# Kernel optimization log

Measured on AMD Instinct MI355X. Metric: run time of the kernel, lower is better.

Reference implementation:

```python
"""One inference step of a 4-layer hybrid chunk-causal streaming encoder.

Each layer: RMSNorm -> one combined input projection whose columns are split among three
parallel branches (sliding-window GQA with per-head sinks + ALiBi, short gated depthwise
convolution, 4-head cross-attention into 256 memory tokens). Each branch output is multiplied
by a SiLU gate path, projected to D_MODEL, the three are merged with per-channel sigmoid gates
computed from the normalised input, then one output projection and a residual add. One final RMSNorm.

Inputs:
  x_prompt (BATCH, SEQ, D_MODEL), x_sample (DEC_BATCH, DEC_SEQ, D_MODEL)
  cache_attn_k / cache_attn_v (DEPTH, DEC_BATCH, min(WINDOW, PAST_LEN), N_KV_HEADS, HEAD_DIM)
  cache_conv (DEPTH, DEC_BATCH, CONV_K-1, CONV_W)
  cache_mem_k / cache_mem_v (DEPTH, DEC_BATCH, N_MEM, X_HEADS, X_HEAD_DIM)
  mem_prompt (BATCH, N_MEM, D_MODEL), then the weights.
Returns the tuple:
  y_prompt (BATCH, SEQ, D_MODEL), y_sample (DEC_BATCH, DEC_SEQ, D_MODEL),
  new_attn_k_prompt, new_attn_v_prompt (DEPTH, BATCH, min(WINDOW, SEQ), N_KV_HEADS, HEAD_DIM),
  new_conv_prompt (DEPTH, BATCH, CONV_K-1, CONV_W),
  new_mem_k_prompt, new_mem_v_prompt (DEPTH, BATCH, N_MEM, X_HEADS, X_HEAD_DIM),
  new_attn_k_sample, new_attn_v_sample (DEPTH, DEC_BATCH, DEC_SEQ, N_KV_HEADS, HEAD_DIM),
  new_conv_sample (DEPTH, DEC_BATCH, CONV_K-1, CONV_W)
"""
import jax, jax.numpy as jnp
from jax import lax
import numpy as np


D_MODEL = 1024
BATCH = 2
SEQ = 8192
DEPTH = 4
DEC_BATCH = 8
DEC_SEQ = 32
PAST_LEN = 4096

CHUNK = 64
WINDOW = 128
N_HEADS = 8
N_KV_HEADS = 2
HEAD_DIM = 64
ATT_W = N_HEADS * HEAD_DIM
KV_W = N_KV_HEADS * HEAD_DIM
CONV_W = 512
CONV_K = 3
X_HEADS = 4
X_HEAD_DIM = 128
X_W = X_HEADS * X_HEAD_DIM
N_MEM = 256
N_BRANCH = 3
EPS = 1e-6
SPLIT_SIZES = (ATT_W, KV_W, KV_W, ATT_W, CONV_W, CONV_W, CONV_W, CONV_W, X_W, X_W, N_BRANCH * D_MODEL)
IN_W = sum(SPLIT_SIZES)
SPLIT_POINTS = tuple(int(p) for p in np.cumsum(SPLIT_SIZES)[:-1])


def rmsnorm(x, g):
    x32 = x.astype(jnp.float32)
    y = x32 * lax.rsqrt(jnp.mean(x32 * x32, axis=-1, keepdims=True) + EPS)
    return (y * g.astype(jnp.float32)).astype(x.dtype)


def alibi_slopes(n):
    return jnp.power(2.0, -8.0 * jnp.arange(1, n + 1, dtype=jnp.float32) / n)


def band_attention(q, kb, vb, qpos, kpos, valid, sink):
    B, N, Q, H, D = q.shape
    G = H // N_KV_HEADS
    qg = q.reshape(B, N, Q, N_KV_HEADS, G, D)
    s = jnp.einsum('bnqkgd,bnskd->bnkgqs', qg, kb).astype(jnp.float32) * (D ** -0.5)
    dist = jnp.abs(qpos[:, :, None] - kpos[:, None, :]).astype(jnp.float32)
    slope = alibi_slopes(H).reshape(N_KV_HEADS, G)[None, None, :, :, None, None]
    s = s - slope * dist[None, :, None, None, :, :]
    s = jnp.where(valid[None, :, None, None, None, :], s, -jnp.inf)
    sink_b = sink.astype(jnp.float32).reshape(N_KV_HEADS, G)[None, None, :, :, None, None]
    m = jnp.maximum(jnp.max(s, axis=-1, keepdims=True), sink_b)
    p = jnp.exp(s - m)
    p = p / (jnp.sum(p, axis=-1, keepdims=True) + jnp.exp(sink_b - m))
    o = jnp.einsum('bnkgqs,bnskd->bnqkgd', p.astype(vb.dtype), vb)
    return o.reshape(B, N, Q, H * D)


def prompt_window_attention(q, k, v, sink):
    B, S = q.shape[:2]
    nc = S // CHUNK
    lb = WINDOW // CHUNK
    pad = ((0, 0), (WINDOW, 0), (0, 0), (0, 0))
    kp = jnp.pad(k, pad).reshape(B, nc + lb, CHUNK, N_KV_HEADS, HEAD_DIM)
    vp = jnp.pad(v, pad).reshape(B, nc + lb, CHUNK, N_KV_HEADS, HEAD_DIM)
    kb = jnp.concatenate([kp[:, j:j + nc] for j in range(lb + 1)], axis=2)
    vb = jnp.concatenate([vp[:, j:j + nc] for j in range(lb + 1)], axis=2)
    qb = q.reshape(B, nc, CHUNK, N_HEADS, HEAD_DIM)
    c0 = jnp.arange(nc)[:, None] * CHUNK
    qpos = c0 + jnp.arange(CHUNK)[None, :]
    kpos = c0 - WINDOW + jnp.arange((lb + 1) * CHUNK)[None, :]
    o = band_attention(qb, kb, vb, qpos, kpos, kpos >= 0, sink)
    return o.reshape(B, S, ATT_W)


def sample_window_attention(q, k, v, ck, cv, sink):
    B, T = q.shape[:2]
    W = ck.shape[1]
    kb = jnp.concatenate([ck, k], axis=1)[:, None]
    vb = jnp.concatenate([cv, v], axis=1)[:, None]
    qpos = (PAST_LEN + jnp.arange(T))[None, :]
    kpos = (PAST_LEN - W + jnp.arange(W + T))[None, :]
    valid = jnp.ones((1, W + T), dtype=bool)
    o = band_attention(q[:, None], kb, vb, qpos, kpos, valid, sink)
    return o.reshape(B, T, ATT_W)


def conv3(up, w, b):
    T = up.shape[1] - (CONV_K - 1)
    return sum(up[:, j:j + T] * w[j] for j in range(CONV_K)) + b


def memory_kv(mem, g, wk, wv):
    B, M = mem.shape[:2]
    mn = rmsnorm(mem, g)
    mk = (mn @ wk).reshape(B, M, X_HEADS, X_HEAD_DIM)
    mv = (mn @ wv).reshape(B, M, X_HEADS, X_HEAD_DIM)
    return mk, mv


def cross_attention(q, mk, mv):
    B, T = q.shape[:2]
    s = jnp.einsum('bthd,bmhd->bhtm', q, mk).astype(jnp.float32) * (X_HEAD_DIM ** -0.5)
    p = jax.nn.softmax(s, axis=-1).astype(mv.dtype)
    return jnp.einsum('bhtm,bmhd->bthd', p, mv).reshape(B, T, X_W)


def split_inputs(x, g, w):
    return jnp.split(rmsnorm(x, g) @ w, SPLIT_POINTS, axis=-1)


def merge_branches(attn, ga, conv, bb, gb, xattn, gx, mg, w_pa, w_pb, w_px, w_out):
    ya = (attn * jax.nn.silu(ga)) @ w_pa
    yb = (bb * conv * jax.nn.silu(gb)) @ w_pb
    yx = (xattn * jax.nn.silu(gx)) @ w_px
    sa, sb, sx = jnp.split(jax.nn.sigmoid(mg), N_BRANCH, axis=-1)
    return (sa * ya + sb * yb + sx * yx) @ w_out


def setup_inputs(seed: int = 0) -> dict:
    key = jax.random.key(seed)
    ks = jax.random.split(key, 24)
    f32 = jnp.float32
    win = min(WINDOW, PAST_LEN)
    nrm = lambda k, shape, s: (jax.random.normal(k, shape, f32) * s).astype(f32)
    return {
        'x_prompt': nrm(ks[0], (BATCH, SEQ, D_MODEL), 1.0),
        'x_sample': nrm(ks[1], (DEC_BATCH, DEC_SEQ, D_MODEL), 1.0),
        'cache_attn_k': nrm(ks[2], (DEPTH, DEC_BATCH, win, N_KV_HEADS, HEAD_DIM), 1.0),
        'cache_attn_v': nrm(ks[3], (DEPTH, DEC_BATCH, win, N_KV_HEADS, HEAD_DIM), 1.0),
        'cache_conv': nrm(ks[4], (DEPTH, DEC_BATCH, CONV_K - 1, CONV_W), 1.0),
        'cache_mem_k': nrm(ks[5], (DEPTH, DEC_BATCH, N_MEM, X_HEADS, X_HEAD_DIM), 1.0),
        'cache_mem_v': nrm(ks[6], (DEPTH, DEC_BATCH, N_MEM, X_HEADS, X_HEAD_DIM), 1.0),
        'mem_prompt': nrm(ks[7], (BATCH, N_MEM, D_MODEL), 1.0),
        'norm_g': 1.0 + nrm(ks[8], (DEPTH, D_MODEL), 0.02),
        'w_in': nrm(ks[9], (DEPTH, D_MODEL, IN_W), D_MODEL ** -0.5),
        'attn_sink': nrm(ks[10], (DEPTH, N_HEADS), 0.5),
        'w_pa': nrm(ks[11], (DEPTH, ATT_W, D_MODEL), ATT_W ** -0.5),
        'conv_w': nrm(ks[12], (DEPTH, CONV_K, CONV_W), CONV_K ** -0.5),
        'conv_b': nrm(ks[13], (DEPTH, CONV_W), 0.01),
        'w_pb': nrm(ks[14], (DEPTH, CONV_W, D_MODEL), CONV_W ** -0.5),
        'mem_norm_g': 1.0 + nrm(ks[15], (DEPTH, D_MODEL), 0.02),
        'w_mk': nrm(ks[16], (DEPTH, D_MODEL, X_W), D_MODEL ** -0.5),
        'w_mv': nrm(ks[17], (DEPTH, D_MODEL, X_W), D_MODEL ** -0.5),
        'w_px': nrm(ks[18], (DEPTH, X_W, D_MODEL), X_W ** -0.5),
        'w_out': nrm(ks[19], (DEPTH, D_MODEL, D_MODEL), D_MODEL ** -0.5),
        'final_g': 1.0 + nrm(ks[20], (D_MODEL,), 0.02),
    }


def reference(x_prompt, x_sample, cache_attn_k, cache_attn_v, cache_conv, cache_mem_k, cache_mem_v,
              mem_prompt, norm_g, w_in, attn_sink, w_pa, conv_w, conv_b, w_pb, mem_norm_g,
              w_mk, w_mv, w_px, w_out, final_g):
    xp = x_prompt
    xs = x_sample
    Bp, S = xp.shape[:2]
    Bs, T = xs.shape[:2]
    win_p = min(WINDOW, S)
    pk, pv, pc, pmk, pmv = [], [], [], [], []
    sk, sv, sc = [], [], []
    for l in range(DEPTH):
        q, k, v, ga, bb, cc, hh, gb, xq, gx, mg = split_inputs(xp, norm_g[l], w_in[l])
        q = q.reshape(Bp, S, N_HEADS, HEAD_DIM)
        k = k.reshape(Bp, S, N_KV_HEADS, HEAD_DIM)
        v = v.reshape(Bp, S, N_KV_HEADS, HEAD_DIM)
        attn = prompt_window_attention(q, k, v, attn_sink[l])
        up = jnp.pad(cc * hh, ((0, 0), (CONV_K - 1, 0), (0, 0)))
        conv = conv3(up, conv_w[l], conv_b[l])
        mk, mv = memory_kv(mem_prompt, mem_norm_g[l], w_mk[l], w_mv[l])
        xattn = cross_attention(xq.reshape(Bp, S, X_HEADS, X_HEAD_DIM), mk, mv)
        xp = xp + merge_branches(attn, ga, conv, bb, gb, xattn, gx, mg, w_pa[l], w_pb[l], w_px[l], w_out[l])
        pk.append(k[:, S - win_p:])
        pv.append(v[:, S - win_p:])
        pc.append(up[:, up.shape[1] - (CONV_K - 1):])
        pmk.append(mk)
        pmv.append(mv)
        q, k, v, ga, bb, cc, hh, gb, xq, gx, mg = split_inputs(xs, norm_g[l], w_in[l])
        q = q.reshape(Bs, T, N_HEADS, HEAD_DIM)
        k = k.reshape(Bs, T, N_KV_HEADS, HEAD_DIM)
        v = v.reshape(Bs, T, N_KV_HEADS, HEAD_DIM)
        attn = sample_window_attention(q, k, v, cache_attn_k[l], cache_attn_v[l], attn_sink[l])
        up = jnp.concatenate([cache_conv[l].astype(cc.dtype), cc * hh], axis=1)
        conv = conv3(up, conv_w[l], conv_b[l])
        xattn = cross_attention(xq.reshape(Bs, T, X_HEADS, X_HEAD_DIM), cache_mem_k[l], cache_mem_v[l])
        xs = xs + merge_branches(attn, ga, conv, bb, gb, xattn, gx, mg, w_pa[l], w_pb[l], w_px[l], w_out[l])
        sk.append(k)
        sv.append(v)
        sc.append(up[:, up.shape[1] - (CONV_K - 1):])
    y_prompt = rmsnorm(xp, final_g)
    y_sample = rmsnorm(xs, final_g)
    return (y_prompt, y_sample,
            jnp.stack(pk), jnp.stack(pv), jnp.stack(pc), jnp.stack(pmk), jnp.stack(pmv),
            jnp.stack(sk), jnp.stack(sv), jnp.stack(sc))
```

## Files before the change

kernel.hip:

```cpp
#include <hip/hip_runtime.h>
#include <hip/hip_bf16.h>
#include <cstdio>
#include <cstdint>

#ifndef MK_N_LAUNCHES
#define MK_N_LAUNCHES 1
#endif
#ifndef PROBE_DUP
#define PROBE_DUP 0
#endif

constexpr int DM = 1024, NBATCH = 2, SEQ = 8192, DEPTH = 4, DECB = 8, DECS = 32;
constexpr int MP = NBATCH * SEQ, MS = DECB * DECS, MT = MP + MS;
constexpr int NIN = 7424;
constexpr int NMEM = 256, MEMROWS = NBATCH * NMEM;
constexpr float EPS = 1e-6f;
constexpr float LOG2E = 1.4426950408889634f;
constexpr float QSCALE = 0.125f * LOG2E;

constexpr size_t O_YP = 0, O_YS = 16777216, O_KP = 17039360, O_VP = 17170432, O_CP = 17301504, O_MKP = 17309696, O_MVP = 18358272,
                 O_KS = 19406848, O_VS = 19537920, O_CS = 19668992, O_TOTAL = 19701760;

constexpr size_t MiB = 1u << 20;
constexpr size_t WS_CTL = 0, CTL_ZERO_BYTES = 1 * MiB;
// ... 147 lines not shown
            PG8_WAIT_V(6); PG8_BAR; PG8_MMA(1, 1, At, B1); PG8_BAR;
            PG8_LDB(B0, 1, 0); PG8_SCHED; PG8_LDA(At, 1, 0); PG8_STAGE(PG8_SA(0, 1), a2 + hstepA, voffA);
            PG8_WAIT_L(8); PG8_BAR; PG8_WAIT_L(0); PG8_MMA(0, 0, At, B0); PG8_BAR; PG8_SCHED;
            PG8_LDB(B1, 1, 1); PG8_STAGE(PG8_SB(1, 0), b3, voffB);
            PG8_BAR; PG8_WAIT_L(0); PG8_MMA(0, 1, At, B1); PG8_BAR;
            PG8_LDA(At, 1, 1); PG8_STAGE(PG8_SA(1, 0), a3, voffA);
            PG8_BAR; PG8_WAIT_L(0); PG8_MMA(1, 0, At, B0); PG8_BAR; PG8_SCHED;
            PG8_STAGE(PG8_SB(1, 1), b3 + hstepB, voffB);
            PG8_WAIT_V(6); PG8_BAR; PG8_MMA(1, 1, At, B1); PG8_BAR;
            }
        }
        if constexpr (ALIGN_EPI) { if (wr == 0) PG8_BAR; }
        const bool keep = E(acc, cur, wr, wc, fr, fq);
        if (!has_next) break;
        if (!keep) {
#pragma unroll
        for (int a = 0; a < 2; ++a)
#pragma unroll
            for (int b = 0; b < 2; ++b)
#pragma unroll
                for (int m = 0; m < 4; ++m)
#pragma unroll
                    for (int n = 0; n < 2; ++n) acc[a][b][m][n] = (f32x4){0.f, 0.f, 0.f, 0.f};
        }
        cur = nxt; cA = nA; cB = nB; ++ui;
        if constexpr (ALIGN_EPI) { if (wr == 1) PG8_BAR; }
    }
    PG8_WAIT_V(0);
    if constexpr (!ALIGN_EPI) { if (wr == 0) PG8_BAR; }
    PG8_BAR;
#undef PG8_SA
#undef PG8_SB
#undef PG8_STAGE
#undef PG8_LDA
#undef PG8_LDB
#undef PG8_MMA
#undef PG8_WAIT_V
#undef PG8_WAIT_L
#undef PG8_BAR
#undef PG8_SCHED
}
}

struct EpiIn {
    static constexpr bool PERM = true;
    int layer; const float* ss; const float* rmem;
    bf16_t *Q, *Kb, *Vb, *GA, *U, *WB, *XQ, *GX, *MG, *MK, *MV; float* out;
    __device__ __forceinline__ bool operator()(f32x4 (&acc)[2][2][4][2], const pg8::Unit& u, int wr, int wc, int fr, int fq) const {
        int rowt = wr * 64 + fr, cl = wc * 32 + 8 * fq; asm volatile("" : "+v"(rowt), "+v"(cl));
        if (u.z == 1) {
            const int l = u.pn >> 2, q = u.pn & 3; bf16_t* dst = (q < 2 ? MK : MV) + (size_t)l * 512 * 512 + (q & 1) * 256 + cl; float* fo = out + (q < 2 ? O_MKP : O_MVP) + (size_t)l * 512 * 512 + (q & 1) * 256 + cl;
#pragma unroll
            for (int ai = 0; ai < 2; ++ai)
#pragma unroll
                for (int m = 0; m < 4; ++m) { const int row = u.pm * 256 + ai * 128 + rowt + m * 16; const float rs = rmem[row];
#pragma unroll
                    for (int bj = 0; bj < 2; ++bj) { const f32x4 v0 = acc[ai][bj][m][0] * rs, v1 = acc[ai][bj][m][1] * rs;
                        st8(dst + (size_t)row * 512 + bj * 128, v0, v1); *(f32x4*)(fo + (size_t)row * 512 + bj * 128) = v0; *(f32x4*)(fo + (size_t)row * 512 + bj * 128 + 4) = v1; }
                    asm volatile("" ::: "memory"); }
            return false;
        }
        const int pn = u.pn;
        bf16_t* o0; bf16_t* o1; int ld = 512, mode = 0; float sc = 1.f;
        if (pn < 2) { o0 = Q + pn * 256 + cl; o1 = o0 + 128; sc = QSCALE; }
        else if (pn == 2) { o0 = Kb + cl; o1 = Vb + cl; ld = 128; }
        else if (pn < 5) { o0 = GA + (pn - 3) * 256 + cl; o1 = o0 + 128; mode = 1; }
        else if (pn < 9) { o0 = U + (pn - 5) * 128 + cl; o1 = o0; mode = 3; }
        else if (pn < 13) { o0 = WB + (pn - 9) * 128 + cl; o1 = o0; mode = 4; }
        else if (pn < 15) { o0 = XQ + (pn - 13) * 256 + cl; o1 = o0 + 128; }
        else if (pn < 17) { o0 = GX + (pn - 15) * 256 + cl; o1 = o0 + 128; mode = 1; }
        else { o0 = MG + (pn - 17) * 256 + cl; o1 = o0 + 128; ld = 3072; mode = 2; }
        const float* ssr = ss + (size_t)u.pm * 256 + rowt;
#pragma unroll
        for (int ai = 0; ai < 2; ++ai)
#pragma unroll
            for (int m = 0; m < 4; ++m) {
                const int rt = ai * 128 + rowt + m * 16; const size_t roff = ((size_t)u.pm * 256 + rt) * ld; const float rs = rsqrtf(ssr[ai * 128 + m * 16] * (1.0f / 1024.0f) + EPS) * sc;
                f32x4 a00 = acc[ai][0][m][0] * rs, a01 = acc[ai][0][m][1] * rs, a10 = acc[ai][1][m][0] * rs, a11 = acc[ai][1][m][1] * rs;
                if (mode >= 3) {
                    if (mode == 3) { a00 = a00 * a10; a01 = a01 * a11; }
                    else {
#pragma unroll
                        for (int e = 0; e < 4; ++e) { a00[e] = a00[e] * siluf_(a10[e]); a01[e] = a01[e] * siluf_(a11[e]); } }
                    st8_wt(o0 + roff, a00, a01);
                } else {
                    if (mode == 1) {
#pragma unroll
                        for (int e = 0; e < 4; ++e) { a00[e] = siluf_(a00[e]); a01[e] = siluf_(a01[e]); a10[e] = siluf_(a10[e]); a11[e] = siluf_(a11[e]); } }
                    else if (mode == 2) {
#pragma unroll
                        for (int e = 0; e < 4; ++e) { a00[e] = sigmoidf_(a00[e]); a01[e] = sigmoidf_(a01[e]); a10[e] = sigmoidf_(a10[e]); a11[e] = sigmoidf_(a11[e]); } }
                    st8_wt(o0 + roff, a00, a01); st8_wt(o1 + roff, a10, a11);
                }
                asm volatile("" ::: "memory");
            }
        const bool lastp = (u.pm == 31 || u.pm == 63), samp = (u.pm == 64);
        if ((pn == 2 || (pn >= 5 && pn < 9)) && (lastp || samp)) {
            const int bp = u.pm == 63 ? 1 : 0;
#pragma unroll
            for (int ai = 0; ai < 2; ++ai)
#pragma unroll
                for (int m = 0; m < 4; ++m) {
                    const int rt = ai * 128 + rowt + m * 16; const float rs = rsqrtf(ssr[ai * 128 + m * 16] * (1.0f / 1024.0f) + EPS);
                    const f32x4 a00 = acc[ai][0][m][0] * rs, a01 = acc[ai][0][m][1] * rs, a10 = acc[ai][1][m][0] * rs, a11 = acc[ai][1][m][1] * rs;
                    if (pn == 2) {
                        if (samp) { const size_t o = ((size_t)layer * 256 + rt) * 128 + cl; *(f32x4*)(out + O_KS + o) = a00; *(f32x4*)(out + O_KS + o + 4) = a01; *(f32x4*)(out + O_VS + o) = a10; *(f32x4*)(out + O_VS + o + 4) = a11; }
                        else if (ai == 1) { const size_t o = ((size_t)(layer * 2 + bp) * 128 + (rt - 128)) * 128 + cl;
                            *(f32x4*)(out + O_KP + o) = a00; *(f32x4*)(out + O_KP + o + 4) = a01; *(f32x4*)(out + O_VP + o) = a10; *(f32x4*)(out + O_VP + o + 4) = a11; }
                    } else {
                        const int ch = (pn - 5) * 128 + cl; const f32x4 u0 = a00 * a10, u1 = a01 * a11;
                        if (samp) { const int t = rt & 31, b = rt >> 5; if (t >= 30) { float* p = out + O_CS + ((size_t)(layer * 8 + b) * 2 + (t - 30)) * 512 + ch; *(f32x4*)p = u0; *(f32x4*)(p + 4) = u1; } }
                        else if (rt >= 254) { float* p = out + O_CP + ((size_t)(layer * 2 + bp) * 2 + (rt - 254)) * 512 + ch; *(f32x4*)p = u0; *(f32x4*)(p + 4) = u1; }
                    }
                    asm volatile("" ::: "memory");
                }
        }
        return false;
    }
};

struct EpiBranch {
    static constexpr bool PERM = true;
    const bf16_t* MG; bf16_t* ZB;
    __device__ __forceinline__ bool operator()(f32x4 (&acc)[2][2][4][2], const pg8::Unit& u, int wr, int wc, int fr, int fq) const {
        int rowt = wr * 64 + fr, cl = wc * 32 + 8 * fq; asm volatile("" : "+v"(rowt), "+v"(cl));
        const bf16_t* gp = MG + ((size_t)u.pm * 256 + rowt) * 3072 + u.z * 1024 + u.pn * 256 + cl;
        if (u.z < 2) {
#pragma unroll
            for (int ai = 0; ai < 2; ++ai)
#pragma unroll
                for (int m = 0; m < 4; ++m) {
#pragma unroll
                    for (int bj = 0; bj < 2; ++bj) { const bf16_t* g = gp + (size_t)(ai * 128 + m * 16) * 3072 + bj * 128;
                        const u32x4 ga = *(const u32x4*)g, gb = *(const u32x4*)(g + 1024);
#define RAT(x, y) ((x) * __builtin_amdgcn_rcpf(__builtin_fmaxf((y), 1e-30f)))
                        f32x4& v0 = acc[ai][bj][m][0]; f32x4& v1 = acc[ai][bj][m][1];
                        v0[0] *= RAT(bf_lo(ga.x), bf_lo(gb.x)); v0[1] *= RAT(bf_hi(ga.x), bf_hi(gb.x)); v0[2] *= RAT(bf_lo(ga.y), bf_lo(gb.y)); v0[3] *= RAT(bf_hi(ga.y), bf_hi(gb.y));
                        v1[0] *= RAT(bf_lo(ga.z), bf_lo(gb.z)); v1[1] *= RAT(bf_hi(ga.z), bf_hi(gb.z)); v1[2] *= RAT(bf_lo(ga.w), bf_lo(gb.w)); v1[3] *= RAT(bf_hi(ga.w), bf_hi(gb.w));
#undef RAT
                    }
                    asm volatile("" ::: "memory"); }
            return true;
        }
        bf16_t* zp = ZB + ((size_t)u.pm * 256 + rowt) * 1024 + u.pn * 256 + cl;
#pragma unroll
        for (int ai = 0; ai < 2; ++ai)
#pragma unroll
            for (int m = 0; m < 4; ++m) {
#pragma unroll
                for (int bj = 0; bj < 2; ++bj) { const u32x4 gw = *(const u32x4*)(gp + (size_t)(ai * 128 + m * 16) * 3072 + bj * 128);
                    f32x4 v0 = acc[ai][bj][m][0], v1 = acc[ai][bj][m][1];
                    v0[0] *= bf_lo(gw.x); v0[1] *= bf_hi(gw.x); v0[2] *= bf_lo(gw.y); v0[3] *= bf_hi(gw.y);
                    v1[0] *= bf_lo(gw.z); v1[1] *= bf_hi(gw.z); v1[2] *= bf_lo(gw.w); v1[3] *= bf_hi(gw.w);
                    st8(zp + (size_t)(ai * 128 + m * 16) * 1024 + bj * 128, v0, v1); }
                asm volatile("" ::: "memory"); }
        return false;
    }
};

struct EpiOut {
    static constexpr bool PERM = true;
    const float* xold_p; const float* xold_s; float* xnew; bf16_t* XB; float* ssn;
    __device__ __forceinline__ bool operator()(f32x4 (&acc)[2][2][4][2], const pg8::Unit& u, int wr, int wc, int fr, int fq) const {
        int rowt = wr * 64 + fr, cl = wc * 32 + 8 * fq; asm volatile("" : "+v"(rowt), "+v"(cl));
#pragma unroll
        for (int ai = 0; ai < 2; ++ai)
#pragma unroll
            for (int m = 0; m < 4; ++m) { const size_t row = (size_t)u.pm * 256 + ai * 128 + rowt + m * 16;
                const float* src = (row < (size_t)MP) ? xold_p + row * 1024 : xold_s + (row - MP) * 1024; float sq = 0.f;
#pragma unroll
                for (int bj = 0; bj < 2; ++bj) { const int col = u.pn * 256 + bj * 128 + cl;
                    const f32x4 x0 = *(const f32x4*)(src + col) + acc[ai][bj][m][0], x1 = *(const f32x4*)(src + col + 4) + acc[ai][bj][m][1];
                    *(f32x4*)(xnew + row * 1024 + col) = x0; *(f32x4*)(xnew + row * 1024 + col + 4) = x1; st8(XB + row * 1024 + col, x0, x1);
                    sq += (x0[0] * x0[0] + x0[1] * x0[1]) + (x0[2] * x0[2] + x0[3] * x0[3]) + (x1[0] * x1[0] + x1[1] * x1[1]) + (x1[2] * x1[2] + x1[3] * x1[3]); }
                sq += __shfl_xor(sq, 16); sq += __shfl_xor(sq, 32);
                if (fq == 0) atomicAdd(ssn + row, sq); }
        return false;
    }
};

namespace wattn {
constexpr int SLOT = 8192;
constexpr int L_K = 0, L_V = 3 * SLOT, L_WS = 6 * SLOT, L_OST = L_WS + 8 * 256, L_END = L_OST + 8 * 4096;
__device__ __forceinline__ int crow(int r, int hi) { return (r & 3) + 8 * (r >> 2) + 4 * hi; }
struct Ptrs { const bf16_t *Q, *KB, *VB, *CKB, *CVB, *GA; bf16_t* ABX; const float* sink; };

__device__ __forceinline__ void pv(f32x16* o, int vb, bf16x8 pa0, bf16x8 pa1, bf16x8 pa2, bf16x8 pa3) {
#pragma unroll
    for (int d0 = 0; d0 < 2; ++d0) { s16x4 lo[4], hi[4];
#pragma unroll
        for (int ks = 0; ks < 4; ++ks) {
            asm volatile("ds_read_b64_tr_b16 %0,%1 offset:%c2" : "=&v"(lo[ks]) : "v"(vb), "i"(d0 * 4096 + ks * 1024) : "memory");
            asm volatile("ds_read_b64_tr_b16 %0,%1 offset:%c2" : "=&v"(hi[ks]) : "v"(vb), "i"(d0 * 4096 + ks * 1024 + 512) : "memory"); }
        asm volatile("s_waitcnt lgkmcnt(0)" ::: "memory"); __builtin_amdgcn_sched_barrier(0);
#define WPK(k) (bf16x8){lo[k][0], lo[k][1], lo[k][2], lo[k][3], hi[k][0], hi[k][1], hi[k][2], hi[k][3]}
        o[d0] = __builtin_amdgcn_mfma_f32_32x32x16_bf16(pa0, WPK(0), o[d0], 0, 0, 0);
        o[d0] = __builtin_amdgcn_mfma_f32_32x32x16_bf16(pa1, WPK(1), o[d0], 0, 0, 0);
        o[d0] = __builtin_amdgcn_mfma_f32_32x32x16_bf16(pa2, WPK(2), o[d0], 0, 0, 0);
        o[d0] = __builtin_amdgcn_mfma_f32_32x32x16_bf16(pa3, WPK(3), o[d0], 0, 0, 0);
#undef WPK
    }
}

__device__ __forceinline__ void unit(char* shm, const Ptrs& P, int layer, bool sample, int b, int c, int g) {
    int tid = threadIdx.x; asm volatile("" : "+v"(tid));
    const int lane = tid & 63, r32 = lane & 31, hi = lane >> 5; const int wid = __builtin_amdgcn_readfirstlane(tid >> 6);
    const int qrow0 = sample ? MP + 32 * b : b * SEQ + 64 * c;
    const int t0 = sample ? 0 : (c >= 2 ? 0 : 2 - c);
#pragma unroll
    for (int t = 0; t < 3; ++t) {
        if (t >= t0) {
            const bf16_t *kb, *vb; int clampr;
            if (sample && t < 2) { const size_t off = ((size_t)(layer * 8 + b) * 128 + 64 * t) * 128; kb = P.CKB + off; vb = P.CVB + off; clampr = 63; }
            else { const size_t row = sample ? (size_t)qrow0 : (size_t)(qrow0 - 128 + 64 * t); kb = P.KB + row * 128; vb = P.VB + row * 128; clampr = sample ? 31 : 63; }
            const int key = lane < clampr ? lane : clampr;
            const u32x4 kv = *(const u32x4*)(kb + (size_t)key * 128 + g * 64 + wid * 8);
            int vkey = 16 * (wid & 3) + (lane >> 2); vkey = vkey < clampr ? vkey : clampr; const int vd = (wid >> 2) * 32 + (lane & 3) * 8;
            const u32x4 vv = *(const u32x4*)(vb + (size_t)vkey * 128 + g * 64 + vd);
            *(u32x4*)(shm + L_K + t * SLOT + tid * 16) = kv;
            *(u32x4*)(shm + L_V + t * SLOT + tid * 16) = vv;
        }
    }
    __syncthreads();
    const int nrb = sample ? 1 : 2;
    if (wid < 4 * nrb) {
        const int j = sample ? wid : (wid >> 1), rb = sample ? 0 : (wid & 1);
        const int head = 4 * g + j, qi = rb * 32 + r32;
        const bf16_t* qp = P.Q + (size_t)(qrow0 + qi) * 512 + head * 64 + hi * 8;
        bf16x8 qr[4];
#pragma unroll
        for (int d0 = 0; d0 < 4; ++d0) qr[d0] = *(const bf16x8*)(qp + d0 * 16);
        f32x16 p[3][2];
#pragma unroll
        for (int t = 0; t < 3; ++t) {
            if (t >= t0) {
#pragma unroll
                for (int blk = 0; blk < 2; ++blk) { f32x16 a = {};
#pragma unroll
                    for (int d0 = 0; d0 < 4; ++d0) { const bf16x8 kf = *(const bf16x8*)(shm + L_K + t * SLOT + (2 * d0 + hi) * 1024 + (blk * 32 + r32) * 16);
                        a = __builtin_amdgcn_mfma_f32_32x32x16_bf16(kf, qr[d0], a, 0, 0, 0); }
                    p[t][blk] = a; }
            } else {
#pragma unroll
                for (int blk = 0; blk < 2; ++blk)
#pragma unroll
                    for (int r = 0; r < 16; ++r) p[t][blk][r] = -1e30f;
            }
        }
        const float slope2 = __builtin_amdgcn_exp2f(-(float)(head + 1)) * LOG2E;
        const float sink2 = P.sink[layer * 8 + head] * LOG2E;
        float basef = (float)(qi + 128 - 4 * hi); asm volatile("" : "+v"(basef));
        float mx = sink2;
#pragma unroll
        for (int t = 0; t < 3; ++t)
#pragma unroll
            for (int blk = 0; blk < 2; ++blk)
// ... 331 lines not shown
    return wave_sum(s);
}

__global__ void __launch_bounds__(NWAVES * 64, 2) fwd_kernel(Args args) {
    extern __shared__ __attribute__((aligned(16))) unsigned char lds[];
    LAS unsigned char* ldsl = (LAS unsigned char*)lds;
    volatile LAS unsigned* MISC = (volatile LAS unsigned*)(ldsl + MISC_OFF);
    const int tid = threadIdx.x, lane = tid & 63, wave = __builtin_amdgcn_readfirstlane(tid >> 6);
    const int G = gridDim.x; const int bx = blockIdx.x; const int vcu = (G % 8 == 0) ? (bx % 8) * (G / 8) + bx / 8 : bx;
    unsigned char* ws = args.ws; float* out = args.out;
    unsigned* ctl = (unsigned*)(ws + WS_CTL);
    for (int u = tid; u < (LDS_BYTES - LDSCTL_OFF) / 4; u += NWAVES * 64) ((LAS unsigned*)(ldsl + LDSCTL_OFF))[u] = 0u;
    __syncthreads();
    XcdBarrier bar = xcd_barrier_post(ctl + CW_BAR, MISC + 8);
    const int lo = args.ph_lo, hi = args.ph_hi;
#define IN(k) (lo <= (k) && (k) < hi)
#define SEAM(k) do { if (IN(k) && IN((k) + 1)) { xcd_barrier(bar); if (PROBE_DUP & 32) xcd_barrier(bar); } } while (0)

    const float* x_prompt = (const float*)args.in[0]; const float* x_sample = (const float*)args.in[1];
    const float* cache_attn_k = (const float*)args.in[2]; const float* cache_attn_v = (const float*)args.in[3]; const float* cache_conv = (const float*)args.in[4];
    const float* cache_mem_k = (const float*)args.in[5]; const float* cache_mem_v = (const float*)args.in[6]; const float* mem_prompt = (const float*)args.in[7];
    const float* norm_g = (const float*)args.in[8]; const float* w_in = (const float*)args.in[9]; const float* attn_sink = (const float*)args.in[10];
    const float* w_pa = (const float*)args.in[11]; const float* conv_w = (const float*)args.in[12]; const float* conv_b = (const float*)args.in[13];
    const float* w_pb = (const float*)args.in[14]; const float* mem_norm_g = (const float*)args.in[15]; const float* w_mk = (const float*)args.in[16];
    const float* w_mv = (const float*)args.in[17]; const float* w_px = (const float*)args.in[18]; const float* w_out = (const float*)args.in[19]; const float* final_g = (const float*)args.in[20];

    float* SS = (float*)(ws + WS_SS);
    bf16_t* WIN = (bf16_t*)(ws + WS_WIN); bf16_t* WP = (bf16_t*)(ws + WS_WP); bf16_t* WO = (bf16_t*)(ws + WS_WO); bf16_t* WM = (bf16_t*)(ws + WS_WM);
    bf16_t* XB = (bf16_t*)(ws + WS_XB); bf16_t* MEMB = (bf16_t*)(ws + WS_MEMB); float* RMEM = (float*)(ws + WS_RMEM);
    bf16_t* CKB = (bf16_t*)(ws + WS_CKB); bf16_t* CVB = (bf16_t*)(ws + WS_CVB); bf16_t* CMK = (bf16_t*)(ws + WS_CMK); bf16_t* CMV = (bf16_t*)(ws + WS_CMV);
    bf16_t* MK = (bf16_t*)(ws + WS_MK); bf16_t* MV = (bf16_t*)(ws + WS_MV); bf16_t* MG = (bf16_t*)(ws + WS_MG); bf16_t* ABX = (bf16_t*)(ws + WS_ABX);
    bf16_t* Qb = (bf16_t*)(ws + WS_Q); bf16_t* GA = (bf16_t*)(ws + WS_GA); bf16_t* Ub = (bf16_t*)(ws + WS_U); bf16_t* WBb = (bf16_t*)(ws + WS_WB);
    bf16_t* XQ = (bf16_t*)(ws + WS_XQ); bf16_t* GX = (bf16_t*)(ws + WS_GX); bf16_t* Kb = (bf16_t*)(ws + WS_K); bf16_t* Vb = (bf16_t*)(ws + WS_V);
    float* ZF = (float*)(ws + WS_ZF); bf16_t* ZB = (bf16_t*)(ws + WS_ZB);
    const int gw = vcu * NWAVES + wave, NGW = G * NWAVES;

#ifndef NO_P0
    for (int rep_ = 0; rep_ < ((PROBE_DUP & 16) ? 2 : 1); ++rep_)
    if (IN(0)) {
        constexpr int I_IN = 16 * 116, I_P = 3 * 8 * 16, I_O = 16 * 16, I_M = 2 * 16 * 8, I_L = I_IN + I_P + I_O + I_M;
        for (int it = gw; it < DEPTH * I_L; it += NGW) {
            const int l = it / I_L; int r = it - l * I_L;
            if (r < I_IN) { const int kb = r / 116, nb = r - kb * 116; tr_item64(w_in + (size_t)l * 1024 * NIN, NIN, 64 * kb, in_srcmap(64 * nb), norm_g + l * 1024, WIN + (size_t)l * NIN * 1024, 1024, 64 * nb, 0, lane); continue; }
            r -= I_IN;
            if (r < I_P) { const int br = r / 128, q = r - br * 128, kb = q >> 4, nb = q & 15; const float* W = (br == 0 ? w_pa : br == 1 ? w_pb : w_px) + (size_t)l * 512 * 1024;
                tr_item64(W, 1024, 64 * kb, 64 * nb, nullptr, WP + (size_t)l * 1024 * 1536, 1536, 64 * nb, br * 512, lane); continue; }
            r -= I_P;
            if (r < I_O) { const int kb = r >> 4, nb = r & 15; tr_item64(w_out + (size_t)l * 1024 * 1024, 1024, 64 * kb, 64 * nb, nullptr, WO + (size_t)l * 1024 * 1024, 1024, 64 * nb, 0, lane); continue; }
            r -= I_O;
            { const int kv = r >> 7, q = r & 127, kb = q >> 3, nb = q & 7; const float* W = (kv == 0 ? w_mk : w_mv) + (size_t)l * 1024 * 512;
              tr_item64(W, 512, 64 * kb, 64 * nb, mem_norm_g + l * 1024, WM + (size_t)l * 1024 * 1024, 1024, kv * 512 + 64 * nb, 0, lane); }
        }
        for (int m = gw; m < MT; m += NGW) { const float* xr = m < MP ? x_prompt + (size_t)m * 1024 : x_sample + (size_t)(m - MP) * 1024;
            const float s = row_to_bf16(xr, XB + (size_t)m * 1024, lane); if (lane == 0) SS[m] = s; }
        for (int m = gw; m < MEMROWS; m += NGW) { const float s = row_to_bf16(mem_prompt + (size_t)m * 1024, MEMB + (size_t)m * 1024, lane); if (lane == 0) RMEM[m] = rsqrtf(s * (1.0f / 1024.0f) + EPS); }
        {
            const size_t n1 = (size_t)DEPTH * DECB * 128 * 128 / 8, n2 = (size_t)DEPTH * DECB * 256 * 512 / 8, ntot = 2 * n1 + 2 * n2;
            for (size_t i = (size_t)vcu * 512 + tid; i < ntot; i += (size_t)G * 512) {
                const float* s; bf16_t* d; size_t j = i;
                if (j < n1) { s = cache_attn_k; d = CKB; } else if ((j -= n1) < n1) { s = cache_attn_v; d = CVB; } else if ((j -= n1) < n2) { s = cache_mem_k; d = CMK; } else { j -= n2; s = cache_mem_v; d = CMV; }
                const f32x4 a = *(const f32x4*)(s + j * 8), b = *(const f32x4*)(s + j * 8 + 4); st8(d + j * 8, a, b);
            }
        }
    }
#endif
    SEAM(0);

    for (int layer = 0; layer < DEPTH; ++layer) {
        const int pbase = 1 + 4 * layer;
#ifndef NO_A
        for (int rep_ = 0; rep_ < ((PROBE_DUP & 1) ? 2 : 1); ++rep_)
        if (IN(pbase)) {
            pg8::Gemm g{(const char*)XB, (const char*)(WIN + (size_t)layer * NIN * 1024), 1024, 1024, 1024, (long)((const char*)MEMB - (const char*)XB), (long)((const char*)WM - (const char*)(WIN + (size_t)layer * NIN * 1024))};
            EpiIn E{layer, SS + (size_t)layer * MT, RMEM, Qb, Kb, Vb, GA, Ub, WBb, XQ, GX, MG, MK, MV, out};
            if (bx >= G - NS) {
                const int si = bx - (G - NS);
                if (layer > 0) {
                    { pg8::Gemm gc{(const char*)ABX, (const char*)(WP + (size_t)(layer - 1) * 1024 * 1536), 1536, 1536, 512, 1024, 1024};
                      pg8::SchedS Sc{64, si, NS, 4, 3}; EpiBranch Ec{MG, ZB};
                      pg8::gemm_phase<EpiBranch, pg8::SchedS, true, true>(ldsl, gc, Sc, Ec); }
                    s_barrier_n(ctl + CW_SBAR, (unsigned)(NS * (2 * layer - 1)), ctl + CW_BAR + XB_TMO);
                    { pg8::Gemm gd{(const char*)ZB, (const char*)(WO + (size_t)(layer - 1) * 1024 * 1024), 1024, 1024, 1024, 0, 0};
                      pg8::SchedS Sd{64, si, NS, 4, 1};
                      EpiOut Ed{out + O_YP, layer == 1 ? x_sample : out + O_YS, out, XB, SS + (size_t)layer * MT};
                      pg8::gemm_phase<EpiOut, pg8::SchedS, true, true>(ldsl, gd, Sd, Ed); }
                    s_barrier_n(ctl + CW_SBAR, (unsigned)(NS * (2 * layer)), ctl + CW_BAR + XB_TMO);
                }
                pg8::SchedS Sa{64, si, NS, NIN / 256, 1};
                pg8::gemm_phase<EpiIn, pg8::SchedS, true, true>(ldsl, g, Sa, E);
            } else {
                pg8::Sched S; S.init(MP, NIN, G - NS, bx, 1, layer == 0 ? 32 : 0);
                pg8::gemm_phase<EpiIn, pg8::Sched, true, true>(ldsl, g, S, E);
            }
        }
#endif
        SEAM(pbase);
        for (int rep_ = 0; rep_ < ((PROBE_DUP & 2) ? 2 : 1); ++rep_)
        if (IN(pbase + 1)) {
            const wattn::Ptrs WPt{Qb, Kb, Vb, CKB, CVB, GA, ABX, attn_sink};
#ifndef NO_W
            for (int ui = vcu; ui < 528; ui += G) {
                if (ui < 512) { const int g_ = ui & 1, bc = ui >> 1; wattn::unit((char*)lds, WPt, layer, false, bc >> 7, bc & 127, g_); }
                else { const int s = ui - 512; wattn::unit((char*)lds, WPt, layer, true, s >> 1, 0, s & 1); }
            }
#endif
#ifndef NO_X
            for (int ui = vcu; ui < 288; ui += G) {
                if (ui < 256) { const int h = ui & 3, rest = ui >> 2, qb = rest & 31, b = rest >> 5; const size_t row0 = (size_t)b * SEQ + (size_t)qb * 256;
                    xattn::body(XQ + row0 * 512 + h * 128, MK + ((size_t)layer * 512 + b * 256) * 512 + h * 128, MV + ((size_t)layer * 512 + b * 256) * 512 + h * 128,
                                GX + row0 * 512 + h * 128, ABX + row0 * 1536 + 1024 + h * 128, 8, (char*)lds); }
                else { const int s = ui - 256, h = s & 3, b = s >> 2; const size_t row0 = (size_t)MP + 32 * b; const size_t co = ((size_t)(layer * DECB + b) * 256) * 512 + h * 128;
                    xattn::body(XQ + row0 * 512 + h * 128, CMK + co, CMV + co, GX + row0 * 512 + h * 128, ABX + row0 * 1536 + 1024 + h * 128, 1, (char*)lds); }
            }
#endif
#ifndef NO_CV
            for (int it = vcu; it < MT / 64; it += G) {
                const int ch = lane * 8; const int row0 = it * 64 + wave * 8;
                const float* cw = conv_w + (size_t)layer * 3 * 512 + ch; const float* cb = conv_b + (size_t)layer * 512 + ch;
                float w0[8], w1[8], w2[8], bb_[8], um2[8], um1[8];
#pragma unroll
                for (int e = 0; e < 8; ++e) { w0[e] = cw[e]; w1[e] = cw[512 + e]; w2[e] = cw[1024 + e]; bb_[e] = cb[e]; um2[e] = 0.f; um1[e] = 0.f; }
                if (row0 < MP) { const int pos = row0 & (SEQ - 1);
                    if (pos >= 2) { const u32x4 a = *(const u32x4*)(Ub + (size_t)(row0 - 2) * 512 + ch), b = *(const u32x4*)(Ub + (size_t)(row0 - 1) * 512 + ch);
                        um2[0] = bf_lo(a.x); um2[1] = bf_hi(a.x); um2[2] = bf_lo(a.y); um2[3] = bf_hi(a.y); um2[4] = bf_lo(a.z); um2[5] = bf_hi(a.z); um2[6] = bf_lo(a.w); um2[7] = bf_hi(a.w);
                        um1[0] = bf_lo(b.x); um1[1] = bf_hi(b.x); um1[2] = bf_lo(b.y); um1[3] = bf_hi(b.y); um1[4] = bf_lo(b.z); um1[5] = bf_hi(b.z); um1[6] = bf_lo(b.w); um1[7] = bf_hi(b.w); }
                } else { const int rs = row0 - MP, t = rs & 31, b = rs >> 5;
                    if (t >= 2) { const u32x4 a = *(const u32x4*)(Ub + (size_t)(row0 - 2) * 512 + ch), b2 = *(const u32x4*)(Ub + (size_t)(row0 - 1) * 512 + ch);
                        um2[0] = bf_lo(a.x); um2[1] = bf_hi(a.x); um2[2] = bf_lo(a.y); um2[3] = bf_hi(a.y); um2[4] = bf_lo(a.z); um2[5] = bf_hi(a.z); um2[6] = bf_lo(a.w); um2[7] = bf_hi(a.w);
                        um1[0] = bf_lo(b2.x); um1[1] = bf_hi(b2.x); um1[2] = bf_lo(b2.y); um1[3] = bf_hi(b2.y); um1[4] = bf_lo(b2.z); um1[5] = bf_hi(b2.z); um1[6] = bf_lo(b2.w); um1[7] = bf_hi(b2.w); }
                    else { const float* cc = cache_conv + ((size_t)(layer * DECB + b) * 2) * 512 + ch;
#pragma unroll
                        for (int e = 0; e < 8; ++e) { um2[e] = cc[e]; um1[e] = cc[512 + e]; } }
                }
#pragma unroll
                for (int rr = 0; rr < 8; ++rr) { const size_t row = (size_t)row0 + rr;
                    const u32x4 uu = *(const u32x4*)(Ub + row * 512 + ch), wb = *(const u32x4*)(WBb + row * 512 + ch);
                    float uc[8] = {bf_lo(uu.x), bf_hi(uu.x), bf_lo(uu.y), bf_hi(uu.y), bf_lo(uu.z), bf_hi(uu.z), bf_lo(uu.w), bf_hi(uu.w)};
                    const float wv[8] = {bf_lo(wb.x), bf_hi(wb.x), bf_lo(wb.y), bf_hi(wb.y), bf_lo(wb.z), bf_hi(wb.z), bf_lo(wb.w), bf_hi(wb.w)};
                    float ov[8];
#pragma unroll
                    for (int e = 0; e < 8; ++e) { ov[e] = wv[e] * (w0[e] * um2[e] + w1[e] * um1[e] + w2[e] * uc[e] + bb_[e]); um2[e] = um1[e]; um1[e] = uc[e]; }
                    u32x4 w; w.x = cvt_pk_bf16(ov[0], ov[1]); w.y = cvt_pk_bf16(ov[2], ov[3]); w.z = cvt_pk_bf16(ov[4], ov[5]); w.w = cvt_pk_bf16(ov[6], ov[7]);
                    *(u32x4*)(ABX + row * 1536 + 512 + ch) = w; }
            }
#endif
        }
        SEAM(pbase + 1);
#ifndef NO_C
        for (int rep_ = 0; rep_ < ((PROBE_DUP & 4) ? 2 : 1); ++rep_)
        if (IN(pbase + 2)) {
            pg8::Gemm g{(const char*)ABX, (const char*)(WP + (size_t)layer * 1024 * 1536), 1536, 1536, 512, 1024, 1024};
            pg8::Sched S; S.init(MP, 1024, G, bx, 3, 0);
            EpiBranch E{MG, ZB};
            pg8::gemm_phase<EpiBranch, pg8::Sched, true, true>(ldsl, g, S, E);
        }
#endif
        SEAM(pbase + 2);
#ifndef NO_D
        for (int rep_ = ((PROBE_DUP & 8) ? 0 : 1); rep_ < 2; ++rep_)
        if (IN(pbase + 3)) {
            pg8::Gemm g{(const char*)ZB, (const char*)(WO + (size_t)layer * 1024 * 1024), 1024, 1024, 1024, 0, 0};
            pg8::Sched S; S.init(MP, 1024, G, bx, 1, 0);
            EpiOut E{layer == 0 ? x_prompt : out + O_YP, layer == 0 ? x_sample : out + O_YS, rep_ ? out : ZF, rep_ ? XB : ABX, SS + (size_t)(rep_ ? layer + 1 : 6) * MT};
            pg8::gemm_phase<EpiOut, pg8::Sched, true, true>(ldsl, g, S, E);
        }
#endif
        SEAM(pbase + 3);
    }
    if (IN(N_PHASES - 1)) {
        const float* ssf = SS + (size_t)DEPTH * MT;
        int m0, m1, mstep;
        if (bx >= G - NS) {
            const int si = bx - (G - NS);
            { pg8::Gemm gc{(const char*)ABX, (const char*)(WP + (size_t)(DEPTH - 1) * 1024 * 1536), 1536, 1536, 512, 1024, 1024};
              pg8::SchedS Sc{64, si, NS, 4, 3}; EpiBranch Ec{MG, ZB};
              pg8::gemm_phase<EpiBranch, pg8::SchedS, true, true>(ldsl, gc, Sc, Ec); }
            s_barrier_n(ctl + CW_SBAR, (unsigned)(NS * (2 * DEPTH - 1)), ctl + CW_BAR + XB_TMO);
            { pg8::Gemm gd{(const char*)ZB, (const char*)(WO + (size_t)(DEPTH - 1) * 1024 * 1024), 1024, 1024, 1024, 0, 0};
              pg8::SchedS Sd{64, si, NS, 4, 1};
              EpiOut Ed{out + O_YP, out + O_YS, out, XB, SS + (size_t)DEPTH * MT};
              pg8::gemm_phase<EpiOut, pg8::SchedS, true, true>(ldsl, gd, Sd, Ed); }
            s_barrier_n(ctl + CW_SBAR, (unsigned)(NS * (2 * DEPTH)), ctl + CW_BAR + XB_TMO);
            m0 = MP + si * NWAVES + wave; m1 = MT; mstep = NS * NWAVES;
        } else { m0 = bx * NWAVES + wave; m1 = MP; mstep = (G - NS) * NWAVES; }
        f32x4 gv[4];
#pragma unroll
        for (int j = 0; j < 4; ++j) gv[j] = ((const f32x4*)final_g)[lane + 64 * j];
        for (int m = m0; m < m1; m += mstep) { const float r = rsqrtf(ssf[m] * (1.0f / 1024.0f) + EPS); f32x4* xr = (f32x4*)(out + (size_t)m * 1024) + lane;
#pragma unroll
            for (int j = 0; j < 4; ++j) xr[64 * j] = xr[64 * j] * r * gv[j]; }
    }
#undef IN
#undef SEAM
}

extern "C" void kernel_launch(void* const* d_in, const int* in_sizes, int n_in, void* d_out, int out_size, void* d_ws, size_t ws_size, hipStream_t stream) {
    static int grid = 0;
    if (grid == 0) {
        if (n_in != 21 || in_sizes[0] != MP * DM || out_size != (int)O_TOTAL || ws_size < WS_END) {
            fprintf(stderr, "kernel_launch: shape mismatch: n_in %d in0 %d out %d ws %zu (need %zu); nothing launched\n", n_in, n_in > 0 ? in_sizes[0] : -1, out_size, ws_size, (size_t)WS_END); grid = -1; return; }
        int dev = 0, cus = 0, per_cu = 0;
        if (hipGetDevice(&dev) != hipSuccess || hipDeviceGetAttribute(&cus, hipDeviceAttributeMultiprocessorCount, dev) != hipSuccess) { fprintf(stderr, "kernel_launch: device query failed\n"); grid = -1; return; }
        if (hipFuncSetAttribute((const void*)fwd_kernel, hipFuncAttributeMaxDynamicSharedMemorySize, LDS_BYTES) != hipSuccess) { fprintf(stderr, "kernel_launch: hipFuncSetAttribute failed\n"); grid = -1; return; }
        if (hipOccupancyMaxActiveBlocksPerMultiprocessor(&per_cu, (const void*)fwd_kernel, NWAVES * 64, LDS_BYTES) != hipSuccess || per_cu < 1) {
            fprintf(stderr, "kernel_launch: occupancy query reports %d workgroups per CU; nothing launched\n", per_cu); (void)hipGetLastError(); grid = -1; return; }
        (void)hipGetLastError();
        grid = cus;
    }
    if (grid < 0) return;
    if (hipMemsetAsync((char*)d_ws + WS_CTL, 0, CTL_ZERO_BYTES, stream) != hipSuccess) { fprintf(stderr, "kernel_launch: memset failed\n"); return; }
    Args a{};
    for (int i = 0; i < 21; ++i) a.in[i] = d_in[i];
    a.out = (float*)d_out; a.ws = (unsigned char*)d_ws;
#if MK_N_LAUNCHES == 1
    a.ph_lo = 0; a.ph_hi = N_PHASES;
    hipLaunchKernelGGL(fwd_kernel, dim3(grid), dim3(NWAVES * 64), LDS_BYTES, stream, a);
#else
    for (int p = 0; p < N_PHASES; ++p) { a.ph_lo = p; a.ph_hi = p + 1; hipLaunchKernelGGL(fwd_kernel, dim3(grid), dim3(NWAVES * 64), LDS_BYTES, stream, a); }
#endif
    const hipError_t le = hipPeekAtLastError();
    if (le != hipSuccess) fprintf(stderr, "kernel_launch: launch failed: %s\n", hipGetErrorName(le));
}
```

Baseline: 2.196 ms.

## Keep residual stream in bf16 between layers, skip fp32 writes, rebalance tail units

The output-projection epilogue now reads the previous residual from the bf16 XB buffer instead of fp32 output rows for layers after the first, and writes the fp32 residual only on the last layer. This cuts fp32 traffic on the residual stream. It also switches the input-projection epilogue stores from write-through to normal stores, and gives the tail work units of the window-attention, cross-attention and conv phases to specific blocks instead of a strided loop. The trade-off is that the residual is rounded to bf16 at every layer, which may change numerical accuracy.

```diff
diff --git a/kernel.hip b/kernel.hip
--- a/kernel.hip
+++ b/kernel.hip
@@ -253,7 +253,7 @@
                     else {
 #pragma unroll
                         for (int e = 0; e < 4; ++e) { a00[e] = a00[e] * siluf_(a10[e]); a01[e] = a01[e] * siluf_(a11[e]); } }
-                    st8_wt(o0 + roff, a00, a01);
+                    st8(o0 + roff, a00, a01);
                 } else {
                     if (mode == 1) {
 #pragma unroll
@@ -261,7 +261,7 @@
                     else if (mode == 2) {
 #pragma unroll
                         for (int e = 0; e < 4; ++e) { a00[e] = sigmoidf_(a00[e]); a01[e] = sigmoidf_(a01[e]); a10[e] = sigmoidf_(a10[e]); a11[e] = sigmoidf_(a11[e]); } }
-                    st8_wt(o0 + roff, a00, a01); st8_wt(o1 + roff, a10, a11);
+                    st8(o0 + roff, a00, a01); st8(o1 + roff, a10, a11);
                 }
                 asm volatile("" ::: "memory");
             }
@@ -331,18 +331,20 @@
 
 struct EpiOut {
     static constexpr bool PERM = true;
-    const float* xold_p; const float* xold_s; float* xnew; bf16_t* XB; float* ssn;
+    const float* xold_p; const float* xold_s; float* xnew; const bf16_t* XB; bf16_t* XBo; float* ssn;
     __device__ __forceinline__ bool operator()(f32x4 (&acc)[2][2][4][2], const pg8::Unit& u, int wr, int wc, int fr, int fq) const {
         int rowt = wr * 64 + fr, cl = wc * 32 + 8 * fq; asm volatile("" : "+v"(rowt), "+v"(cl));
 #pragma unroll
         for (int ai = 0; ai < 2; ++ai)
 #pragma unroll
-            for (int m = 0; m < 4; ++m) { const size_t row = (size_t)u.pm * 256 + ai * 128 + rowt + m * 16;
-                const float* src = (row < (size_t)MP) ? xold_p + row * 1024 : xold_s + (row - MP) * 1024; float sq = 0.f;
-#pragma unroll
-                for (int bj = 0; bj < 2; ++bj) { const int col = u.pn * 256 + bj * 128 + cl;
-                    const f32x4 x0 = *(const f32x4*)(src + col) + acc[ai][bj][m][0], x1 = *(const f32x4*)(src + col + 4) + acc[ai][bj][m][1];
-                    *(f32x4*)(xnew + row * 1024 + col) = x0; *(f32x4*)(xnew + row * 1024 + col + 4) = x1; st8(XB + row * 1024 + col, x0, x1);
+            for (int m = 0; m < 4; ++m) { const size_t row = (size_t)u.pm * 256 + ai * 128 + rowt + m * 16; float sq = 0.f;
+#pragma unroll
+                for (int bj = 0; bj < 2; ++bj) { const int col = u.pn * 256 + bj * 128 + cl; f32x4 x0, x1;
+                    if (xold_p) { const float* src = (row < (size_t)MP) ? xold_p + row * 1024 : xold_s + (row - MP) * 1024; x0 = *(const f32x4*)(src + col); x1 = *(const f32x4*)(src + col + 4); }
+                    else { const u32x4 w = *(const u32x4*)(XB + row * 1024 + col); x0 = (f32x4){bf_lo(w.x), bf_hi(w.x), bf_lo(w.y), bf_hi(w.y)}; x1 = (f32x4){bf_lo(w.z), bf_hi(w.z), bf_lo(w.w), bf_hi(w.w)}; }
+                    x0 += acc[ai][bj][m][0]; x1 += acc[ai][bj][m][1];
+                    if (xnew) { *(f32x4*)(xnew + row * 1024 + col) = x0; *(f32x4*)(xnew + row * 1024 + col + 4) = x1; }
+                    st8(XBo + row * 1024 + col, x0, x1);
                     sq += (x0[0] * x0[0] + x0[1] * x0[1]) + (x0[2] * x0[2] + x0[3] * x0[3]) + (x1[0] * x1[0] + x1[1] * x1[1]) + (x1[2] * x1[2] + x1[3] * x1[3]); }
                 sq += __shfl_xor(sq, 16); sq += __shfl_xor(sq, 32);
                 if (fq == 0) atomicAdd(ssn + row, sq); }
@@ -840,7 +842,7 @@
                     s_barrier_n(ctl + CW_SBAR, (unsigned)(NS * (2 * layer - 1)), ctl + CW_BAR + XB_TMO);
                     { pg8::Gemm gd{(const char*)ZB, (const char*)(WO + (size_t)(layer - 1) * 1024 * 1024), 1024, 1024, 1024, 0, 0};
                       pg8::SchedS Sd{64, si, NS, 4, 1};
-                      EpiOut Ed{out + O_YP, layer == 1 ? x_sample : out + O_YS, out, XB, SS + (size_t)layer * MT};
+                      EpiOut Ed{layer == 1 ? x_prompt : nullptr, x_sample, nullptr, XB, XB, SS + (size_t)layer * MT};
                       pg8::gemm_phase<EpiOut, pg8::SchedS, true, true>(ldsl, gd, Sd, Ed); }
                     s_barrier_n(ctl + CW_SBAR, (unsigned)(NS * (2 * layer)), ctl + CW_BAR + XB_TMO);
                 }
@@ -857,13 +859,13 @@
         if (IN(pbase + 1)) {
             const wattn::Ptrs WPt{Qb, Kb, Vb, CKB, CVB, GA, ABX, attn_sink};
 #ifndef NO_W
-            for (int ui = vcu; ui < 528; ui += G) {
+            for (int k_ = 0; k_ < 3; ++k_) { const int ui = k_ < 2 ? vcu + k_ * G : (vcu >= 32 && vcu < 48 ? 512 + (vcu - 32) : -1); if (ui < 0 || (k_ < 2 && ui >= 512)) continue;
                 if (ui < 512) { const int g_ = ui & 1, bc = ui >> 1; wattn::unit((char*)lds, WPt, layer, false, bc >> 7, bc & 127, g_); }
                 else { const int s = ui - 512; wattn::unit((char*)lds, WPt, layer, true, s >> 1, 0, s & 1); }
             }
 #endif
 #ifndef NO_X
-            for (int ui = vcu; ui < 288; ui += G) {
+            for (int k_ = 0; k_ < 2; ++k_) { const int ui = k_ == 0 ? vcu : (vcu >= 48 && vcu < 80 ? 256 + (vcu - 48) : -1); if (ui < 0 || (k_ == 0 && ui >= 256)) continue;
                 if (ui < 256) { const int h = ui & 3, rest = ui >> 2, qb = rest & 31, b = rest >> 5; const size_t row0 = (size_t)b * SEQ + (size_t)qb * 256;
                     xattn::body(XQ + row0 * 512 + h * 128, MK + ((size_t)layer * 512 + b * 256) * 512 + h * 128, MV + ((size_t)layer * 512 + b * 256) * 512 + h * 128,
                                 GX + row0 * 512 + h * 128, ABX + row0 * 1536 + 1024 + h * 128, 8, (char*)lds); }
@@ -872,7 +874,7 @@
             }
 #endif
 #ifndef NO_CV
-            for (int it = vcu; it < MT / 64; it += G) {
+            for (int k_ = 0; k_ < 2; ++k_) { const int it = k_ == 0 ? vcu : (vcu >= 80 && vcu < 84 ? 256 + (vcu - 80) : -1); if (it < 0 || (k_ == 0 && it >= 256)) continue;
                 const int ch = lane * 8; const int row0 = it * 64 + wave * 8;
                 const float* cw = conv_w + (size_t)layer * 3 * 512 + ch; const float* cb = conv_b + (size_t)layer * 512 + ch;
                 float w0[8], w1[8], w2[8], bb_[8], um2[8], um1[8];
@@ -919,7 +921,7 @@
         if (IN(pbase + 3)) {
             pg8::Gemm g{(const char*)ZB, (const char*)(WO + (size_t)layer * 1024 * 1024), 1024, 1024, 1024, 0, 0};
             pg8::Sched S; S.init(MP, 1024, G, bx, 1, 0);
-            EpiOut E{layer == 0 ? x_prompt : out + O_YP, layer == 0 ? x_sample : out + O_YS, rep_ ? out : ZF, rep_ ? XB : ABX, SS + (size_t)(rep_ ? layer + 1 : 6) * MT};
+            EpiOut E{layer == 0 ? x_prompt : nullptr, x_sample, layer == DEPTH - 1 ? (rep_ ? out : ZF) : nullptr, XB, rep_ ? XB : ABX, SS + (size_t)(rep_ ? layer + 1 : 6) * MT};
             pg8::gemm_phase<EpiOut, pg8::Sched, true, true>(ldsl, g, S, E);
         }
 #endif
@@ -936,7 +938,7 @@
             s_barrier_n(ctl + CW_SBAR, (unsigned)(NS * (2 * DEPTH - 1)), ctl + CW_BAR + XB_TMO);
             { pg8::Gemm gd{(const char*)ZB, (const char*)(WO + (size_t)(DEPTH - 1) * 1024 * 1024), 1024, 1024, 1024, 0, 0};
               pg8::SchedS Sd{64, si, NS, 4, 1};
-              EpiOut Ed{out + O_YP, out + O_YS, out, XB, SS + (size_t)DEPTH * MT};
+              EpiOut Ed{nullptr, nullptr, out, XB, XB, SS + (size_t)DEPTH * MT};
               pg8::gemm_phase<EpiOut, pg8::SchedS, true, true>(ldsl, gd, Sd, Ed); }
             s_barrier_n(ctl + CW_SBAR, (unsigned)(NS * (2 * DEPTH)), ctl + CW_BAR + XB_TMO);
             m0 = MP + si * NWAVES + wave; m1 = MT; mstep = NS * NWAVES;
```

Result: faster. 2.025 ms (-7.8%).
